# Performance work log

Hardware: AMD Instinct MI355X
Metric: run time of the kernel (lower is better)

## Reference

```python
"""Hybrid decoder trunk: 4 layers of an interleaved + parallel hybrid with Hymba-style meta tokens.

Even layers: RG-LRU (Griffin) and chunked gated linear attention (GLA) run as parallel head
groups behind one combined input projection and one output projection. Odd layers: multi-head
latent attention (DeepSeek-V3 MLA) with a decoupled rotary key. Every branch is gated
Mamba-block style by a SiLU path of its own width. Pre-RMSNorm, plain residual adds, final RMSNorm.

Inputs : x (BATCH, SEQ, D_MODEL) float32, positions (BATCH, SEQ) int32, learned parameters.
Output : (BATCH, SEQ, D_MODEL); the 16 prepended meta tokens are dropped.
"""
import jax, jax.numpy as jnp
from jax import lax
import numpy as np

D_MODEL = 1024
BATCH = 8
SEQ = 2048
DEPTH = 4

N_META = 16
EPS = 1e-6
RNN_WIDTH = D_MODEL
RNN_BLOCKS = 8
RNN_BLOCK = RNN_WIDTH // RNN_BLOCKS
CONV_WIDTH = 4
RGLRU_C = 8.0
GLA_HEADS = 4
GLA_DK = D_MODEL // 2 // GLA_HEADS
GLA_DV = D_MODEL // GLA_HEADS
GLA_GATE_RANK = 16
GLA_TAU = 16.0
GLA_CHUNK = 64
MLA_HEADS = 16
MLA_NOPE = 64
MLA_ROPE = 32
MLA_V = 64
MLA_Q_RANK = D_MODEL // 2
MLA_KV_RANK = D_MODEL // 4
ROPE_BASE = 10000.0
Q_BLOCK = 128

N_AB = (DEPTH + 1) // 2
N_C = DEPTH // 2

EVEN_SPLITS = (RNN_WIDTH, RNN_WIDTH, GLA_HEADS * GLA_DK, GLA_HEADS * GLA_DK,
               GLA_HEADS * GLA_DV, GLA_GATE_RANK, GLA_HEADS * GLA_DV)
EVEN_IN = sum(EVEN_SPLITS)
EVEN_MIX = RNN_WIDTH + GLA_HEADS * GLA_DV
ODD_SPLITS = (MLA_Q_RANK, MLA_KV_RANK, MLA_ROPE, MLA_HEADS * MLA_V)
ODD_IN = sum(ODD_SPLITS)
ODD_MIX = MLA_HEADS * MLA_V


def _split(t, sizes):
    idx = np.cumsum(sizes)[:-1].tolist()
    return jnp.split(t, idx, axis=-1)


def rmsnorm(x, g):
    xf = x.astype(jnp.float32)
    y = xf * lax.rsqrt(jnp.mean(xf * xf, axis=-1, keepdims=True) + EPS)
    return (y * g.astype(jnp.float32)).astype(x.dtype)


def apply_rope(x, cos, sin):
    xf = x.astype(jnp.float32)
    x1, x2 = jnp.split(xf, 2, axis=-1)
    return jnp.concatenate([x1 * cos - x2 * sin, x2 * cos + x1 * sin], axis=-1).astype(x.dtype)


def causal_conv(x, w, b):
    T = x.shape[1]
    xp = jnp.pad(x, ((0, 0), (CONV_WIDTH - 1, 0), (0, 0)))
    y = xp[:, 0:T] * w[0]
    for k in range(1, CONV_WIDTH):
        y = y + xp[:, k:k + T] * w[k]
    return y + b


def rglru(x, gate_a_w, gate_a_b, gate_x_w, gate_x_b, lam):
    B, T, _ = x.shape
    xf = x.astype(jnp.float32)
    xb = xf.reshape(B, T, RNN_BLOCKS, RNN_BLOCK)
    r = jax.nn.sigmoid(jnp.einsum('btgi,gij->btgj', xb, gate_a_w.astype(jnp.float32)).reshape(B, T, RNN_WIDTH)
                       + gate_a_b.astype(jnp.float32))
    i = jax.nn.sigmoid(jnp.einsum('btgi,gij->btgj', xb, gate_x_w.astype(jnp.float32)).reshape(B, T, RNN_WIDTH)
                       + gate_x_b.astype(jnp.float32))
    log_a = -RGLRU_C * r * jax.nn.softplus(-lam.astype(jnp.float32))
    a = jnp.exp(log_a)
    u = jnp.sqrt(-jnp.expm1(2.0 * log_a)) * (i * xf)

    def combine(e1, e2):
        a1, b1 = e1
        a2, b2 = e2
        return a1 * a2, a2 * b1 + b2

    _, h = lax.associative_scan(combine, (a, u), axis=1)
    return h.astype(x.dtype)


def gla_chunked(q, k, v, log_alpha):
    B, T, H, DK = q.shape
    DV = v.shape[-1]
    dtype = v.dtype
    pad = (-N_META) % GLA_CHUNK
    padf = lambda t: jnp.pad(t.astype(jnp.float32), ((0, 0), (pad, 0), (0, 0), (0, 0)))
    q, k, v, la = padf(q), padf(k), padf(v), padf(log_alpha)
    Tp = T + pad
    N = Tp // GLA_CHUNK

    def chunks(t):
        return t.reshape(B, N, GLA_CHUNK, H, t.shape[-1]).transpose(1, 0, 3, 2, 4)

    q, k, v, la = chunks(q), chunks(k), chunks(v), chunks(la)
    b = jnp.cumsum(la, axis=3)
    b_last = b[:, :, :, -1:, :]
    q_dec = q * jnp.exp(b)
    k_inv = k * jnp.exp(-b)
    k_end = k * jnp.exp(b_last - b)
    causal = jnp.tril(jnp.ones((GLA_CHUNK, GLA_CHUNK), dtype=bool))
    s = jnp.where(causal, jnp.einsum('nbhcd,nbhsd->nbhcs', q_dec, k_inv), 0.0)
    o_intra = jnp.einsum('nbhcs,nbhse->nbhce', s, v)

    def step(S, inp):
        qd, ke, vv, bl = inp
        o = jnp.einsum('bhcd,bhde->bhce', qd, S)
        S = jnp.exp(bl)[:, :, 0, :, None] * S + jnp.einsum('bhcd,bhce->bhde', ke, vv)
        return S, o

    S0 = jnp.zeros((B, H, DK, DV), jnp.float32)
    _, o_inter = lax.scan(step, S0, (q_dec, k_end, v, b_last))
    o = (o_intra + o_inter).transpose(1, 0, 3, 2, 4).reshape(B, Tp, H, DV)[:, pad:]
    return o.astype(dtype)


def ab_mixer(h, w_in, conv_w, conv_b, gate_a_w, gate_a_b, gate_x_w, gate_x_b, lam,
             alpha_w, alpha_b, gla_norm, w_out):
    B, T, _ = h.shape
    xa, ga, q, k, v, ad, gb = _split(h @ w_in, EVEN_SPLITS)
    ya = rglru(causal_conv(xa, conv_w, conv_b), gate_a_w, gate_a_b, gate_x_w, gate_x_b, lam)
    ya = ya * jax.nn.silu(ga)
    q = q.reshape(B, T, GLA_HEADS, GLA_DK) * (GLA_DK ** -0.5)
    k = k.reshape(B, T, GLA_HEADS, GLA_DK)
    v = v.reshape(B, T, GLA_HEADS, GLA_DV)
    log_alpha = jax.nn.log_sigmoid((ad @ alpha_w + alpha_b).astype(jnp.float32)) / GLA_TAU
    log_alpha = log_alpha.reshape(B, T, GLA_HEADS, GLA_DK)
    ob = rmsnorm(gla_chunked(q, k, v, log_alpha), gla_norm).reshape(B, T, GLA_HEADS * GLA_DV)
    ob = ob * jax.nn.silu(gb)
    return jnp.concatenate([ya, ob], axis=-1) @ w_out


def causal_mla_attention(q_nope, q_rope, k_nope, k_rope, v):
    T = q_nope.shape[1]
    Tp = -(-T // Q_BLOCK) * Q_BLOCK
    padt = lambda t: jnp.pad(t, ((0, 0), (0, Tp - T)) + ((0, 0),) * (t.ndim - 2))
    q_nope, q_rope, k_nope, k_rope, v = map(padt, (q_nope, q_rope, k_nope, k_rope, v))
    scale = (MLA_NOPE + MLA_ROPE) ** -0.5
    outs = []
    for n in range(Tp // Q_BLOCK):
        q0, q1 = n * Q_BLOCK, (n + 1) * Q_BLOCK
        s = (jnp.einsum('bqhd,bkhd->bhqk', q_nope[:, q0:q1], k_nope[:, :q1])
             + jnp.einsum('bqhr,bkr->bhqk', q_rope[:, q0:q1], k_rope[:, :q1]))
        s = s.astype(jnp.float32) * scale
        qi = jnp.arange(q0, q1)[:, None]
        ki = jnp.arange(q1)[None, :]
        s = jnp.where(ki <= qi, s, -jnp.inf)
        p = jax.nn.softmax(s, axis=-1).astype(v.dtype)
        outs.append(jnp.einsum('bhqk,bkhd->bqhd', p, v[:, :q1]))
    return jnp.concatenate(outs, axis=1)[:, :T]


def mla_mixer(h, w_in, q_norm, w_q_up, kv_norm, w_kv_up, w_out, cos, sin):
    B, T, _ = h.shape
    cq, ckv, k_rope, gate = _split(h @ w_in, ODD_SPLITS)
    q = (rmsnorm(cq, q_norm) @ w_q_up).reshape(B, T, MLA_HEADS, MLA_NOPE + MLA_ROPE)
    q_nope, q_rope = q[..., :MLA_NOPE], q[..., MLA_NOPE:]
    kv = (rmsnorm(ckv, kv_norm) @ w_kv_up).reshape(B, T, MLA_HEADS, MLA_NOPE + MLA_V)
    k_nope, v = kv[..., :MLA_NOPE], kv[..., MLA_NOPE:]
    q_rope = apply_rope(q_rope, cos[:, :, None, :], sin[:, :, None, :])
    k_rope = apply_rope(k_rope, cos, sin)
    o = causal_mla_attention(q_nope, q_rope, k_nope, k_rope, v).reshape(B, T, ODD_MIX)
    return (o * jax.nn.silu(gate)) @ w_out


def setup_inputs(seed: int = 0) -> dict:
    key = jax.random.key(seed)
    ks = iter(jax.random.split(key, 32))
    nrm = lambda shape, scale: jax.random.normal(next(ks), shape, jnp.float32) * scale
    u = jax.random.uniform(next(ks), (N_AB, RNN_WIDTH), jnp.float32, 0.9, 0.999)
    s = u ** (1.0 / RGLRU_C)
    lam = jnp.log(s) - jnp.log1p(-s)
    return {
        "x": nrm((BATCH, SEQ, D_MODEL), 1.0),
        "positions": jnp.broadcast_to(jnp.arange(SEQ, dtype=jnp.int32)[None], (BATCH, SEQ)),
        "meta_tokens": nrm((N_META, D_MODEL), 1.0),
        "ab_norm": 1.0 + nrm((N_AB, D_MODEL), 0.1),
        "ab_w_in": nrm((N_AB, D_MODEL, EVEN_IN), D_MODEL ** -0.5),
        "ab_conv_w": nrm((N_AB, CONV_WIDTH, RNN_WIDTH), CONV_WIDTH ** -0.5),
        "ab_conv_b": nrm((N_AB, RNN_WIDTH), 0.01),
        "ab_gate_a_w": nrm((N_AB, RNN_BLOCKS, RNN_BLOCK, RNN_BLOCK), RNN_BLOCK ** -0.5),
        "ab_gate_a_b": nrm((N_AB, RNN_WIDTH), 0.01),
        "ab_gate_x_w": nrm((N_AB, RNN_BLOCKS, RNN_BLOCK, RNN_BLOCK), RNN_BLOCK ** -0.5),
        "ab_gate_x_b": nrm((N_AB, RNN_WIDTH), 0.01),
        "ab_lru_lambda": lam,
        "ab_alpha_w": nrm((N_AB, GLA_GATE_RANK, GLA_HEADS * GLA_DK), GLA_GATE_RANK ** -0.5),
        "ab_alpha_b": nrm((N_AB, GLA_HEADS * GLA_DK), 0.1),
        "ab_gla_norm": 1.0 + nrm((N_AB, GLA_DV), 0.1),
        "ab_w_out": nrm((N_AB, EVEN_MIX, D_MODEL), EVEN_MIX ** -0.5),
        "c_norm": 1.0 + nrm((N_C, D_MODEL), 0.1),
        "c_w_in": nrm((N_C, D_MODEL, ODD_IN), D_MODEL ** -0.5),
        "c_q_norm": 1.0 + nrm((N_C, MLA_Q_RANK), 0.1),
        "c_w_q_up": nrm((N_C, MLA_Q_RANK, MLA_HEADS * (MLA_NOPE + MLA_ROPE)), MLA_Q_RANK ** -0.5),
        "c_kv_norm": 1.0 + nrm((N_C, MLA_KV_RANK), 0.1),
        "c_w_kv_up": nrm((N_C, MLA_KV_RANK, MLA_HEADS * (MLA_NOPE + MLA_V)), MLA_KV_RANK ** -0.5),
        "c_w_out": nrm((N_C, ODD_MIX, D_MODEL), ODD_MIX ** -0.5),
        "final_norm": 1.0 + nrm((D_MODEL,), 0.1),
    }


def reference(x, positions, meta_tokens, ab_norm, ab_w_in, ab_conv_w, ab_conv_b, ab_gate_a_w,
              ab_gate_a_b, ab_gate_x_w, ab_gate_x_b, ab_lru_lambda, ab_alpha_w, ab_alpha_b,
              ab_gla_norm, ab_w_out, c_norm, c_w_in, c_q_norm, c_w_q_up, c_kv_norm, c_w_kv_up,
              c_w_out, final_norm):
    B = x.shape[0]
    meta = jnp.broadcast_to(meta_tokens.astype(x.dtype)[None], (B, N_META, D_MODEL))
    h = jnp.concatenate([meta, x], axis=1)
    meta_pos = jnp.broadcast_to(jnp.arange(N_META, dtype=positions.dtype)[None], (B, N_META))
    pos = jnp.concatenate([meta_pos, positions + N_META], axis=1)
    inv_freq = ROPE_BASE ** (-jnp.arange(0, MLA_ROPE, 2, dtype=jnp.float32) / MLA_ROPE)
    ang = pos.astype(jnp.float32)[..., None] * inv_freq
    cos, sin = jnp.cos(ang), jnp.sin(ang)
    for layer in range(DEPTH):
        j = layer // 2
        if layer % 2 == 0:
            h = h + ab_mixer(rmsnorm(h, ab_norm[j]), ab_w_in[j], ab_conv_w[j], ab_conv_b[j],
                             ab_gate_a_w[j], ab_gate_a_b[j], ab_gate_x_w[j], ab_gate_x_b[j],
                             ab_lru_lambda[j], ab_alpha_w[j], ab_alpha_b[j], ab_gla_norm[j],
                             ab_w_out[j])
        else:
            h = h + mla_mixer(rmsnorm(h, c_norm[j]), c_w_in[j], c_q_norm[j], c_w_q_up[j],
                              c_kv_norm[j], c_w_kv_up[j], c_w_out[j], cos, sin)
    h = rmsnorm(h, final_norm)
    return h[:, N_META:]
```

## Files before the change

### kernel.hip

```cpp
#include <hip/hip_runtime.h>
#include <hip/hip_cooperative_groups.h>
#include <cstdio>
#include <cmath>
namespace cg = cooperative_groups;

typedef unsigned short bf16_t;
typedef short bf16x8 __attribute__((ext_vector_type(8)));
typedef float f32x4 __attribute__((ext_vector_type(4)));
typedef unsigned u32x4 __attribute__((ext_vector_type(4)));
typedef unsigned u32x2 __attribute__((ext_vector_type(2)));

constexpr int T_ = 2064;
constexpr int M_ = 8 * T_;
constexpr int TP_ = 2112;
constexpr float EPS_ = 1e-6f;
constexpr int SMEM_BYTES = 75776;
constexpr float QSCALE_MLA = 0.10206207261596575f * 1.4426950408889634f;

constexpr size_t W_PER_J = 11796480;
constexpr size_t W_IN_E = 0, W_OUT_E = 5373952, W_IN_O = 7471104, W_Q = 9437184, W_KV = 10223616, W_O = 10747904;

struct Params {
  const float* x; const int* positions; const float* meta;
  const float *ab_norm, *ab_w_in, *ab_conv_w, *ab_conv_b, *ab_gate_a_w, *ab_gate_a_b, *ab_gate_x_w, *ab_gate_x_b,
// ... 27 lines not shown
  unsigned char* r = b;
  w.XA = (bf16_t*)r; r += (size_t)M_ * 2048;
  w.GA = (bf16_t*)r; r += (size_t)M_ * 2048;
  w.Q = (bf16_t*)r; r += (size_t)M_ * 1024;
  w.K = (bf16_t*)r; r += (size_t)M_ * 1024;
  w.V = (bf16_t*)r; r += (size_t)M_ * 2048;
  w.GB = (bf16_t*)r; r += (size_t)M_ * 2048;
  w.AD = (bf16_t*)r; r += (size_t)M_ * 32;
  w.SSQ = (float*)r; r += (size_t)M_ * 128;
  w.BL = (float*)r; r += (size_t)8 * 4 * 33 * 128 * 4;
  r = b;
  w.CQ = (bf16_t*)r; r += (size_t)M_ * 1024;
  w.CKV = (bf16_t*)r; r += (size_t)M_ * 512;
  w.GATE = (bf16_t*)r; r += (size_t)M_ * 2048;
  w.KR = (bf16_t*)r; r += (size_t)M_ * 64;
  w.QB = (bf16_t*)r; r += (size_t)M_ * 3072;
  w.KN = (bf16_t*)r; r += (size_t)M_ * 2048;
  w.VT = (bf16_t*)r; r += (size_t)128 * 64 * TP_ * 2;
  w.W = (bf16_t*)opaque_ptr((unsigned char*)p.out);
  return w;
}

__device__ __forceinline__ unsigned cvt_pk_bf16(float lo, float hi) {
  unsigned r; asm("v_cvt_pk_bf16_f32 %0, %1, %2" : "=v"(r) : "v"(lo), "v"(hi)); return r;
}
__device__ __forceinline__ float bf2f(bf16_t v) { return __uint_as_float(((unsigned)v) << 16); }
__device__ __forceinline__ float bflo(unsigned v) { return __uint_as_float(v << 16); }
__device__ __forceinline__ float bfhi(unsigned v) { return __uint_as_float(v & 0xffff0000u); }
__device__ __forceinline__ bf16_t f2bf(float f) { return (bf16_t)(cvt_pk_bf16(f, 0.f) & 0xffffu); }
__device__ __forceinline__ float sigmoidf_(float x) { return __builtin_amdgcn_rcpf(1.f + __expf(-x)); }
__device__ __forceinline__ float siluf_(float x) { return x * __builtin_amdgcn_rcpf(1.f + __expf(-x)); }
__device__ __forceinline__ bf16x8 as_bf16x8(u32x4 v) { return __builtin_bit_cast(bf16x8, v); }
__device__ __forceinline__ int opaque_tid() { int t = threadIdx.x; asm volatile("" : "+v"(t)); return t; }
__device__ __forceinline__ int xcd_bid(int bid) { const int gpx = gridDim.x >> 3; return (bid & 7) * gpx + (bid >> 3); }
__device__ __forceinline__ int opaque_bid() { int t = blockIdx.x; asm volatile("" : "+s"(t)); return t; }
#define MFMA16(a, b, c) __builtin_amdgcn_mfma_f32_16x16x32_bf16((a), (b), (c), 0, 0, 0)

__shared__ __attribute__((aligned(16))) unsigned char smem[SMEM_BYTES + 16];

#define XB_TMO      128
#define XB_XCNT(j)  (256  + 64 * (j))
#define XB_XSUB(j)  (1280 + 64 * (j))
#define XB_XGEN(j)  (2304 + 64 * (j))
#define XB_TOP      3328
#define XB_TOPGEN   3392
#define XCD_BAR_WORDS 3456
#define XB_SPIN_CAP (1u << 18)
// ... 140 lines not shown
  }
  for (size_t idx = gtid; idx < (size_t)M_ * 16; idx += gsz) {
    const int row = (int)(idx >> 4), i = (int)(idx & 15);
    const int b = row / T_, t = row - b * T_;
    const int pos = t < 16 ? t : p.positions[b * 2048 + (t - 16)] + 16;
    const float angf = (float)pos * p.inv_freq[i];
    const double rev = (double)angf * 0.15915494309189533577;
    const float fr = (float)(rev - rint(rev));
    ws.ROPE[idx] = make_float2(__builtin_amdgcn_cosf(fr), __builtin_amdgcn_sinf(fr));
  }
}

#ifndef REP_GEMM
#define REP_GEMM 1
#endif
#ifndef REP_ATTN
#define REP_ATTN 1
#endif
#ifndef REP_E2
#define REP_E2 1
#endif
enum { EPI_E1 = 0, EPI_O1 = 1, EPI_Q = 2, EPI_KV = 3, EPI_RES = 4 };

template <int EPI>
__device__ __forceinline__ void gemm_epilogue(const WS& ws, const f32x4 (&acc)[4][4], const float (&rs)[4], int tok0, int n0,
                                              int wm, int wn, int lr, int lq, bool dry) {
  const int tokw = tok0 + wn * 64 + lr;
  const int nw = n0 + wm * 64;
  if (EPI == EPI_E1) {
    bf16_t* dst; int ld, c;
    if (n0 < 1024) { dst = ws.XA; ld = 1024; c = n0; }
    else if (n0 < 2048) { dst = ws.GA; ld = 1024; c = n0 - 1024; }
    else if (n0 < 2560) { dst = ws.Q; ld = 512; c = n0 - 2048; }
    else if (n0 < 3072) { dst = ws.K; ld = 512; c = n0 - 2560; }
    else if (n0 < 4096) { dst = ws.V; ld = 1024; c = n0 - 3072; }
    else if (n0 < 5120) { dst = ws.GB; ld = 1024; c = n0 - 4096; }
    else { dst = ws.AD; ld = 16; c = 0; }
    const bool isad = n0 >= 5120;
#pragma unroll
    for (int ni = 0; ni < 4; ++ni) {
      if (isad && (wm != 0 || ni != 0)) continue;
#pragma unroll
      for (int ti = 0; ti < 4; ++ti) {
        const f32x4 v = acc[ni][ti] * rs[ti];
        u32x2 pk; pk.x = cvt_pk_bf16(v[0], v[1]); pk.y = cvt_pk_bf16(v[2], v[3]);
        *(u32x2*)(dst + (size_t)(tokw + ti * 16) * ld + c + wm * 64 + ni * 16 + 4 * lq) = pk;
      }
    }
  } else if (EPI == EPI_O1) {
    if (n0 < 1792) {
      bf16_t* dst; int ld, c;
      if (n0 < 512) { dst = ws.CQ; ld = 512; c = n0; }
      else if (n0 < 768) { dst = ws.CKV; ld = 256; c = n0 - 512; }
      else { dst = ws.GATE; ld = 1024; c = n0 - 768; }
#pragma unroll
      for (int ni = 0; ni < 4; ++ni)
#pragma unroll
        for (int ti = 0; ti < 4; ++ti) {
          const f32x4 v = acc[ni][ti] * rs[ti];
          u32x2 pk; pk.x = cvt_pk_bf16(v[0], v[1]); pk.y = cvt_pk_bf16(v[2], v[3]);
          *(u32x2*)(dst + (size_t)(tokw + ti * 16) * ld + c + wm * 64 + ni * 16 + 4 * lq) = pk;
        }
    } else if (wm == 0) {
#pragma unroll
      for (int ti = 0; ti < 4; ++ti) {
        const int tok = tokw + ti * 16;
        const f32x4 x1 = acc[0][ti] * rs[ti], x2 = acc[1][ti] * rs[ti];
        float o1[4], o2[4];
#pragma unroll
        for (int jj = 0; jj < 4; ++jj) {
          const float2 cs = ws.ROPE[(size_t)tok * 16 + 4 * lq + jj];
          o1[jj] = x1[jj] * cs.x - x2[jj] * cs.y;
          o2[jj] = x2[jj] * cs.x + x1[jj] * cs.y;
        }
        u32x2 pk; pk.x = cvt_pk_bf16(o1[0], o1[1]); pk.y = cvt_pk_bf16(o1[2], o1[3]);
        *(u32x2*)(ws.KR + (size_t)tok * 32 + 4 * lq) = pk;
        pk.x = cvt_pk_bf16(o2[0], o2[1]); pk.y = cvt_pk_bf16(o2[2], o2[3]);
        *(u32x2*)(ws.KR + (size_t)tok * 32 + 16 + 4 * lq) = pk;
      }
    }
  } else if (EPI == EPI_Q) {
#pragma unroll
    for (int ni = 0; ni < 4; ++ni)
#pragma unroll
      for (int ti = 0; ti < 4; ++ti) {
        const f32x4 v = acc[ni][ti] * rs[ti];
        u32x2 pk; pk.x = cvt_pk_bf16(v[0], v[1]); pk.y = cvt_pk_bf16(v[2], v[3]);
        *(u32x2*)(ws.QB + (size_t)(tokw + ti * 16) * 1536 + nw + ni * 16 + 4 * lq) = pk;
      }
  } else if (EPI == EPI_KV) {
    const int hd = nw >> 7;
    const bool isv = (nw & 127) >= 64;
    if (!isv) {
#pragma unroll
      for (int ni = 0; ni < 4; ++ni)
#pragma unroll
        for (int ti = 0; ti < 4; ++ti) {
          const f32x4 v = acc[ni][ti] * rs[ti];
          u32x2 pk; pk.x = cvt_pk_bf16(v[0], v[1]); pk.y = cvt_pk_bf16(v[2], v[3]);
          *(u32x2*)(ws.KN + (size_t)(tokw + ti * 16) * 1024 + hd * 64 + ni * 16 + 4 * lq) = pk;
        }
    } else {
#pragma unroll
      for (int ti = 0; ti < 4; ++ti) {
        const int tok = tokw + ti * 16;
        const int b = tok / T_, t = tok - b * T_;
        bf16_t* vb = ws.VT + ((size_t)(b * 16 + hd) * 64) * TP_ + t;
#pragma unroll
        for (int ni = 0; ni < 4; ++ni) {
          const f32x4 v = acc[ni][ti] * rs[ti];
#pragma unroll
          for (int jj = 0; jj < 4; ++jj) vb[(size_t)(ni * 16 + 4 * lq + jj) * TP_] = f2bf(v[jj]);
        }
      }
    }
  } else {
#pragma unroll
    for (int ni = 0; ni < 4; ++ni)
#pragma unroll
      for (int ti = 0; ti < 4; ++ti) {
        const size_t off = (size_t)(tokw + ti * 16) * 1024 + nw + ni * 16 + 4 * lq;
        const u32x2 hi = *(const u32x2*)(ws.HHI + off), lo = *(const u32x2*)(ws.HLO + off);
        const float h0 = bflo(hi.x) + bflo(lo.x) + acc[ni][ti][0], h1 = bfhi(hi.x) + bfhi(lo.x) + acc[ni][ti][1];
        const float h2 = bflo(hi.y) + bflo(lo.y) + acc[ni][ti][2], h3 = bfhi(hi.y) + bfhi(lo.y) + acc[ni][ti][3];
        u32x2 nh; nh.x = cvt_pk_bf16(h0, h1); nh.y = cvt_pk_bf16(h2, h3);
        u32x2 nl; nl.x = cvt_pk_bf16(h0 - bflo(nh.x), h1 - bfhi(nh.x)); nl.y = cvt_pk_bf16(h2 - bflo(nh.y), h3 - bfhi(nh.y));
        if (!dry) { *(u32x2*)(ws.HHI + off) = nh; *(u32x2*)(ws.HLO + off) = nl; }
      }
  }
}

__device__ __forceinline__ float sumsq8(bf16x8 v) {
  const u32x4 u = __builtin_bit_cast(u32x4, v);
  float s = 0.f, t;
  t = bflo(u.x); s += t * t; t = bfhi(u.x); s += t * t; t = bflo(u.y); s += t * t; t = bfhi(u.y); s += t * t;
  t = bflo(u.z); s += t * t; t = bfhi(u.z); s += t * t; t = bflo(u.w); s += t * t; t = bfhi(u.w); s += t * t;
  return s;
}
__device__ __forceinline__ void tile_of(int pos, int ntn, int& mt, int& nt) {
  const int full = 128 * ntn;
  if (pos < full) { const int panel = pos / (8 * ntn); const int rem = pos - panel * 8 * ntn; nt = rem >> 3; mt = panel * 8 + (rem & 7); }
  else { mt = 128; nt = pos - full; }
}
template <bool RS, int EPI>
__device__ __forceinline__ void gemm_stream(const WS& ws, const bf16_t* A0, const bf16_t* A1, int lda, int ktsplit, int kstride,
                                            const bf16_t* __restrict__ W, int K, float invK, int ntn, int ntiles, int bid, bool dry) {
  unsigned char* As = smem;
  unsigned char* Bs = smem + 32768;
  const int tid = opaque_tid(), lane = tid & 63, w = tid >> 6, wm = w >> 1, wn = w & 1, lr = lane & 15, lq = lane >> 4;
  const int G = gridDim.x;
  const int nk = K >> 6;
  if (bid < ntiles) {
    const int my_tiles = (ntiles - 1 - bid) / G + 1;
    const int last_id = bid + (my_tiles - 1) * G;
    const int S = my_tiles * nk;
    f32x4 acc[4][4];
#pragma unroll
    for (int a = 0; a < 4; ++a)
#pragma unroll
      for (int b = 0; b < 4; ++b) acc[a][b] = (f32x4){0.f, 0.f, 0.f, 0.f};
    u32x4 ra0[4], rb0[4], ra1[4], rb1[4];
    float ss[4] = {0.f, 0.f, 0.f, 0.f};
    int l_id = bid, l_kt = 0, c_id = bid, c_kt = 0, st_kt = 0;
    float* rsl = (float*)(smem + 65536);
    const int srow = tid >> 3;
    const int soff = srow * 128 + (((tid & 7) ^ (srow & 7)) << 4);

    auto issue = [&](u32x4 (&ra)[4], u32x4 (&rb)[4]) {
      const int idc = l_id < last_id ? l_id : last_id;
      int mt, nt; tile_of(idc, ntn, mt, nt);
      const bf16_t* A = (l_kt < ktsplit) ? A0 : A1;
      const int kk = (l_kt < ktsplit) ? l_kt : l_kt - ktsplit;
      const bf16_t* ap = A + (size_t)(mt * 128 + srow) * lda + kk * kstride + (tid & 7) * 8;
      const bf16_t* wp = W + (size_t)(nt * 128 + srow) * K + l_kt * 64 + (tid & 7) * 8;
#pragma unroll
      for (int i = 0; i < 4; ++i) {
        ra[i] = *(const u32x4*)(ap + (size_t)i * 32 * lda);
        rb[i] = *(const u32x4*)(wp + (size_t)i * 32 * K);
      }
      if (++l_kt == nk) { l_kt = 0; l_id += G; }
    };
    auto store = [&](const u32x4 (&ra)[4], const u32x4 (&rb)[4], int buf) {
#pragma unroll
      for (int i = 0; i < 4; ++i) {
        if (RS) ss[i] += sumsq8(__builtin_bit_cast(bf16x8, ra[i]));
        *(u32x4*)(As + buf * 16384 + i * 4096 + soff) = ra[i];
        *(u32x4*)(Bs + buf * 16384 + i * 4096 + soff) = rb[i];
      }
      if (RS) {
        if (++st_kt == nk) {
          st_kt = 0;
#pragma unroll
          for (int i = 0; i < 4; ++i) {
            float t = ss[i];
            t += __shfl_xor(t, 1); t += __shfl_xor(t, 2); t += __shfl_xor(t, 4);
            if ((tid & 7) == 0) rsl[srow + 32 * i] = rsqrtf(t * invK + EPS_);
            ss[i] = 0.f;
          }
        }
      }
    };
    auto compute = [&](int buf) {
      const unsigned char* Ab = As + buf * 16384 + (wn * 64 + lr) * 128;
      const unsigned char* Bb = Bs + buf * 16384 + (wm * 64 + lr) * 128;
#pragma unroll
      for (int ks = 0; ks < 2; ++ks) {
        const int sw = ((ks * 4 + lq) ^ (lr & 7)) << 4;
        bf16x8 wf[4], xf[4];
#pragma unroll
        for (int i = 0; i < 4; ++i) {
          wf[i] = *(const bf16x8*)(Bb + i * 2048 + sw);
          xf[i] = *(const bf16x8*)(Ab + i * 2048 + sw);
        }
#pragma unroll
        for (int ni = 0; ni < 4; ++ni)
#pragma unroll
          for (int ti = 0; ti < 4; ++ti) acc[ni][ti] = MFMA16(wf[ni], xf[ti], acc[ni][ti]);
      }
    };
    auto tile_end = [&]() {
      float rs[4] = {1.f, 1.f, 1.f, 1.f};
      if (RS) {
#pragma unroll
        for (int ti = 0; ti < 4; ++ti) rs[ti] = rsl[wn * 64 + ti * 16 + lr];
      }
      int mt, nt; tile_of(c_id, ntn, mt, nt);
      gemm_epilogue<EPI>(ws, acc, rs, mt * 128, nt * 128, wm, wn, lr, lq, dry);
#pragma unroll
      for (int a = 0; a < 4; ++a)
#pragma unroll
        for (int b = 0; b < 4; ++b) acc[a][b] = (f32x4){0.f, 0.f, 0.f, 0.f};
      c_id += G;
    };

    issue(ra0, rb0);
    issue(ra1, rb1);
    store(ra0, rb0, 0);
    __syncthreads();
#pragma unroll 1
    for (int s = 0; s < S; s += 2) {
      issue(ra0, rb0);
      compute(0);
      store(ra1, rb1, 1);
      __syncthreads();
      issue(ra1, rb1);
      compute(1);
      c_kt += 2;
      if (c_kt == nk) { c_kt = 0; tile_end(); }
      store(ra0, rb0, 0);
      __syncthreads();
    }
  }
  __syncthreads();
}

template <bool RS, int EPI>
__device__ __forceinline__ void gemm_glds(const WS& ws, const bf16_t* A0, const bf16_t* A1, int lda, int ktsplit, int kstride,
                                          const bf16_t* __restrict__ W, int K, float invK, int ntn, int ntiles, int bid, bool dry) {
  unsigned char* As = smem;
  unsigned char* Bs = smem + 32768;
  const int tid = opaque_tid(), lane = tid & 63, w = tid >> 6, wm = w >> 1, wn = w & 1, lr = lane & 15, lq = lane >> 4;
  const int G = gridDim.x;
  const int nk = K >> 6;
  if (bid < ntiles) {
    const int my_tiles = (ntiles - 1 - bid) / G + 1;
    const int S = my_tiles * nk;
    f32x4 acc[4][4];
#pragma unroll
    for (int a = 0; a < 4; ++a)
#pragma unroll
      for (int b = 0; b < 4; ++b) acc[a][b] = (f32x4){0.f, 0.f, 0.f, 0.f};
    float ss[4] = {0.f, 0.f, 0.f, 0.f};
    int l_id = bid, l_kt = 0, c_id = bid, c_kt = 0;
    const int lrow = lane >> 3;
    const int lc = (lane & 7) ^ lrow;
    auto issue = [&](int buf) {
      int mt, nt; tile_of(l_id, ntn, mt, nt);
      const bf16_t* A = (l_kt < ktsplit) ? A0 : A1;
      const int kk = (l_kt < ktsplit) ? l_kt : l_kt - ktsplit;
      const bf16_t* ap = A + (size_t)(mt * 128 + w * 32 + lrow) * lda + kk * kstride + lc * 8;
      const bf16_t* wp = W + (size_t)(nt * 128 + w * 32 + lrow) * K + l_kt * 64 + lc * 8;
      unsigned char* la = As + buf * 16384 + w * 4096 + lane * 16;
      unsigned char* lb = Bs + buf * 16384 + w * 4096 + lane * 16;
#pragma unroll
      for (int i = 0; i < 4; ++i) {
        __builtin_amdgcn_global_load_lds((const unsigned*)(ap + (size_t)i * 8 * lda), (unsigned*)(la + i * 1024), 16, 0, 0);
        __builtin_amdgcn_global_load_lds((const unsigned*)(wp + (size_t)i * 8 * K), (unsigned*)(lb + i * 1024), 16, 0, 0);
      }
      if (++l_kt == nk) { l_kt = 0; l_id += G; }
    };
    auto compute = [&](int buf) {
      const unsigned char* Ab = As + buf * 16384 + (wn * 64 + lr) * 128;
      const unsigned char* Bb = Bs + buf * 16384 + (wm * 64 + lr) * 128;
#pragma unroll
      for (int ks = 0; ks < 2; ++ks) {
        const int sw = ((ks * 4 + lq) ^ (lr & 7)) << 4;
        bf16x8 wf[4], xf[4];
#pragma unroll
        for (int i = 0; i < 4; ++i) {
          wf[i] = *(const bf16x8*)(Bb + i * 2048 + sw);
          xf[i] = *(const bf16x8*)(Ab + i * 2048 + sw);
        }
        if (RS) {
#pragma unroll
          for (int i = 0; i < 4; ++i) ss[i] += sumsq8(xf[i]);
        }
#pragma unroll
        for (int ni = 0; ni < 4; ++ni)
#pragma unroll
          for (int ti = 0; ti < 4; ++ti) acc[ni][ti] = MFMA16(wf[ni], xf[ti], acc[ni][ti]);
      }
    };
    auto tile_end = [&]() {
      float rs[4] = {1.f, 1.f, 1.f, 1.f};
      if (RS) {
#pragma unroll
        for (int ti = 0; ti < 4; ++ti) {
          float t = ss[ti];
          t += __shfl_xor(t, 16); t += __shfl_xor(t, 32);
          rs[ti] = rsqrtf(t * invK + EPS_);
          ss[ti] = 0.f;
        }
      }
      int mt, nt; tile_of(c_id, ntn, mt, nt);
      gemm_epilogue<EPI>(ws, acc, rs, mt * 128, nt * 128, wm, wn, lr, lq, dry);
#pragma unroll
      for (int a = 0; a < 4; ++a)
#pragma unroll
        for (int b = 0; b < 4; ++b) acc[a][b] = (f32x4){0.f, 0.f, 0.f, 0.f};
      c_id += G;
    };
    issue(0);
#pragma unroll 1
    for (int s = 0; s < S; ++s) {
      asm volatile("s_waitcnt vmcnt(0)" ::: "memory");
      __builtin_amdgcn_s_barrier();
      asm volatile("" ::: "memory");
      if (s + 1 < S) issue((s + 1) & 1);
      compute(s & 1);
      if (++c_kt == nk) { c_kt = 0; tile_end(); }
    }
  }
  __syncthreads();
}

__device__ __forceinline__ void gla_decay_unit(const Params& p, const WS& ws, int j, int u) {
  const int c = u % 33; const int bh = u / 33; const int hd = bh & 3, b = bh >> 2;
  bf16_t* Qs = (bf16_t*)smem;
  bf16_t* Ks = Qs + 64 * 136;
  float* ADs = (float*)(smem + 2 * 64 * 136 * 2);
  float* HT = ADs + 64 * 16;
  const int tid = opaque_tid();
  const int tbase = 64 * c - 48;
#pragma unroll
  for (int i = 0; i < 4; ++i) {
    const int ci = tid + 256 * i; const int row = ci >> 4, ch = ci & 15; const int t = tbase + row;
    u32x4 qv = (u32x4){0, 0, 0, 0}, kv = (u32x4){0, 0, 0, 0};
    if (t >= 0) {
      qv = *(const u32x4*)(ws.Q + (size_t)(b * T_ + t) * 512 + hd * 128 + ch * 8);
      kv = *(const u32x4*)(ws.K + (size_t)(b * T_ + t) * 512 + hd * 128 + ch * 8);
    }
    *(u32x4*)(Qs + row * 136 + ch * 8) = qv;
    *(u32x4*)(Ks + row * 136 + ch * 8) = kv;
// ... 558 lines not shown
}

__global__ void __launch_bounds__(256, 2) fwd_megakernel(Params p) {
  cg::grid_group grid = cg::this_grid();
  if (p.inv_freq[0] < 0.f) grid.sync();
  volatile LAS unsigned* xst = (volatile LAS unsigned*)(smem + SMEM_BYTES);
  if (threadIdx.x == 0) { xst[0] = 0u; xst[1] = 0u; xst[2] = 0u; xst[3] = 0u; }
  __syncthreads();
  const XcdBarrier xb = xcd_barrier_post((unsigned*)(p.ws + BAR_OFF), xst);
  {
    const WS ws = make_ws(p);
    phase_prologue(p, ws);
  }
  xcd_barrier(xb);
#pragma unroll 1
  for (int layer = 0; layer < 4; ++layer) {
    const int j = layer >> 1;
    if ((layer & 1) == 0) {
      {
        const WS ws = make_ws(p);
        const bf16_t* wb = ws.W + (size_t)j * W_PER_J;
#pragma unroll 1
        for (int rep = 0; rep < REP_GEMM; ++rep)
          gemm_stream<true, EPI_E1>(ws, ws.HHI, nullptr, 1024, 1 << 30, 64, wb + W_IN_E, 1024, 1.f / 1024.f, 41, 129 * 41, xcd_bid(opaque_bid()), false);
      }
      xcd_barrier(xb);
      {
        const WS ws = make_ws(p);
#pragma unroll 1
        for (int u = opaque_bid(); u < 8 * 4 * 33; u += gridDim.x) gla_decay_unit(p, ws, j, u);
      }
      xcd_barrier(xb);
      {
#pragma unroll 1
        for (int rep = 0; rep < REP_E2; ++rep)
#pragma unroll 1
        for (int u = opaque_bid(); u < 512; u += gridDim.x) {
          if (u >= 256) { const WS ws = make_ws(p); rglru_unit(p, ws, j, u - 256, rep < REP_E2 - 1); }
          else { const WS ws = make_ws(p); gla_unit(p, ws, u, rep < REP_E2 - 1); }
        }
      }
      xcd_barrier(xb);
      {
        const WS ws = make_ws(p);
        phase_gla_norm(p, ws, j);
      }
      xcd_barrier(xb);
      {
        const WS ws = make_ws(p);
        const bf16_t* wb = ws.W + (size_t)j * W_PER_J;
#pragma unroll 1
        for (int rep = 0; rep < REP_GEMM; ++rep)
          gemm_stream<false, EPI_RES>(ws, ws.GA, ws.V, 1024, 16, 64, wb + W_OUT_E, 2048, 0.f, 8, 129 * 8, xcd_bid(opaque_bid()), rep < REP_GEMM - 1);
      }
      xcd_barrier(xb);
    } else {
      {
        const WS ws = make_ws(p);
        const bf16_t* wb = ws.W + (size_t)j * W_PER_J;
#pragma unroll 1
        for (int rep = 0; rep < REP_GEMM; ++rep)
          gemm_stream<true, EPI_O1>(ws, ws.HHI, nullptr, 1024, 1 << 30, 64, wb + W_IN_O, 1024, 1.f / 1024.f, 15, 129 * 15, xcd_bid(opaque_bid()), false);
      }
      xcd_barrier(xb);
      {
        const WS ws = make_ws(p);
        const bf16_t* wb = ws.W + (size_t)j * W_PER_J;
#pragma unroll 1
        for (int rep = 0; rep < REP_GEMM; ++rep) {
          gemm_stream<true, EPI_Q>(ws, ws.CQ, nullptr, 512, 1 << 30, 64, wb + W_Q, 512, 1.f / 512.f, 12, 129 * 12, xcd_bid(opaque_bid()), false);
          gemm_stream<true, EPI_KV>(ws, ws.CKV, nullptr, 256, 1 << 30, 64, wb + W_KV, 256, 1.f / 256.f, 16, 129 * 16, xcd_bid((opaque_bid() + (int)(gridDim.x >> 1)) % (int)gridDim.x), false);
        }
      }
      xcd_barrier(xb);
      {
        const WS ws = make_ws(p);
#pragma unroll 1
        for (int rep = 0; rep < REP_ATTN; ++rep)
#pragma unroll 1
        for (int r = 0, b0 = opaque_bid(); r * (int)gridDim.x < 17 * 128; ++r) {
          const int u = r * (int)gridDim.x + ((r & 1) ? (int)gridDim.x - 1 - b0 : b0);
          if (u < 17 * 128) attn_unit(ws, u, rep < REP_ATTN - 1);
          __syncthreads();
        }
      }
      xcd_barrier(xb);
      {
        const WS ws = make_ws(p);
        const bf16_t* wb = ws.W + (size_t)j * W_PER_J;
#pragma unroll 1
        for (int rep = 0; rep < REP_GEMM; ++rep)
          gemm_stream<false, EPI_RES>(ws, ws.QB, nullptr, 1536, 1 << 30, 96, wb + W_O, 1024, 0.f, 8, 129 * 8, xcd_bid(opaque_bid()), rep < REP_GEMM - 1);
      }
      xcd_barrier(xb);
    }
  }
  {
    const WS ws = make_ws(p);
    phase_final(p, ws);
  }
}

extern "C" void kernel_launch(void* const* d_in, const int* in_sizes, int n_in, void* d_out, int out_size, void* d_ws,
                              size_t ws_size, hipStream_t stream) {
  static int grid_blocks = 0;
  if (!grid_blocks) {
    int dev = 0, cus = 0, per_cu = 0;
    hipGetDevice(&dev);
    hipDeviceGetAttribute(&cus, hipDeviceAttributeMultiprocessorCount, dev);
    hipOccupancyMaxActiveBlocksPerMultiprocessor(&per_cu, fwd_megakernel, 256, 0);
    if (per_cu < 1) per_cu = 1;
    if (per_cu > 2) per_cu = 2;
    grid_blocks = cus * per_cu;
  }
  Params p{};
// ... 17 lines not shown
```

Before: 2.593 ms.

## Use 129-row M tiles for residual GEMMs to drop the tail tile row

The residual output GEMMs move from 128-row M tiles with a separate 129th tail tile row to 129-row tiles. The extra row is carried as a fifth MFMA column fragment loaded by one thread row, so there are 128×8 tiles instead of 129×8 and the ragged tail pass disappears. Other changes: bf16 packing now goes through the compiler's vector conversion instead of inline asm, the epilogue scaling is wrapped in asm barriers, and the unused global_load_lds GEMM variant is removed. The cost is a fifth of extra MFMA work per tile (most of the fifth fragment's results are discarded), more registers, and a sched_barrier that may hurt instruction interleaving.

```diff
diff --git a/kernel.hip b/kernel.hip
--- a/kernel.hip
+++ b/kernel.hip
@@ -73,7 +73,17 @@
 }
 
 __device__ __forceinline__ unsigned cvt_pk_bf16(float lo, float hi) {
-  unsigned r; asm("v_cvt_pk_bf16_f32 %0, %1, %2" : "=v"(r) : "v"(lo), "v"(hi)); return r;
+  typedef float f32x2_t __attribute__((ext_vector_type(2)));
+  typedef __bf16 bf16x2_t __attribute__((ext_vector_type(2)));
+  const f32x2_t v = {lo, hi};
+  const bf16x2_t r = __builtin_convertvector(v, bf16x2_t);
+  return __builtin_bit_cast(unsigned, r);
+}
+__device__ __forceinline__ f32x4 scale4(f32x4 a, float r) {
+  asm volatile("" : "+v"(r));
+  float x0 = a[0] * r, x1 = a[1] * r, x2 = a[2] * r, x3 = a[3] * r;
+  asm volatile("" : "+v"(x0), "+v"(x1), "+v"(x2), "+v"(x3));
+  return (f32x4){x0, x1, x2, x3};
 }
 __device__ __forceinline__ float bf2f(bf16_t v) { return __uint_as_float(((unsigned)v) << 16); }
 __device__ __forceinline__ float bflo(unsigned v) { return __uint_as_float(v << 16); }
@@ -260,10 +270,11 @@
 #endif
 enum { EPI_E1 = 0, EPI_O1 = 1, EPI_Q = 2, EPI_KV = 3, EPI_RES = 4 };
 
-template <int EPI>
-__device__ __forceinline__ void gemm_epilogue(const WS& ws, const f32x4 (&acc)[4][4], const float (&rs)[4], int tok0, int n0,
+template <int EPI, int TI>
+__device__ __forceinline__ void gemm_epilogue(const WS& ws, const f32x4 (&acc)[4][TI], const float (&rs)[TI], int tok0, int n0,
                                               int wm, int wn, int lr, int lq, bool dry) {
-  const int tokw = tok0 + wn * 64 + lr;
+  auto tokr = [&](int ti) { return tok0 + (ti < 4 ? wn * 64 + ti * 16 : 128 + wn * 16) + lr; };
+  auto okr = [&](int ti) { return ti < 4 || (wn == 0 && lr == 0); };
   const int nw = n0 + wm * 64;
   if (EPI == EPI_E1) {
     bf16_t* dst; int ld, c;
@@ -279,10 +290,10 @@
     for (int ni = 0; ni < 4; ++ni) {
       if (isad && (wm != 0 || ni != 0)) continue;
 #pragma unroll
-      for (int ti = 0; ti < 4; ++ti) {
-        const f32x4 v = acc[ni][ti] * rs[ti];
+      for (int ti = 0; ti < TI; ++ti) {
+        const f32x4 v = scale4(acc[ni][ti], rs[ti]);
         u32x2 pk; pk.x = cvt_pk_bf16(v[0], v[1]); pk.y = cvt_pk_bf16(v[2], v[3]);
-        *(u32x2*)(dst + (size_t)(tokw + ti * 16) * ld + c + wm * 64 + ni * 16 + 4 * lq) = pk;
+        if (okr(ti)) *(u32x2*)(dst + (size_t)tokr(ti) * ld + c + wm * 64 + ni * 16 + 4 * lq) = pk;
       }
     }
   } else if (EPI == EPI_O1) {
@@ -294,16 +305,16 @@
 #pragma unroll
       for (int ni = 0; ni < 4; ++ni)
 #pragma unroll
-        for (int ti = 0; ti < 4; ++ti) {
-          const f32x4 v = acc[ni][ti] * rs[ti];
+        for (int ti = 0; ti < TI; ++ti) {
+          const f32x4 v = scale4(acc[ni][ti], rs[ti]);
           u32x2 pk; pk.x = cvt_pk_bf16(v[0], v[1]); pk.y = cvt_pk_bf16(v[2], v[3]);
-          *(u32x2*)(dst + (size_t)(tokw + ti * 16) * ld + c + wm * 64 + ni * 16 + 4 * lq) = pk;
+          if (okr(ti)) *(u32x2*)(dst + (size_t)tokr(ti) * ld + c + wm * 64 + ni * 16 + 4 * lq) = pk;
         }
     } else if (wm == 0) {
 #pragma unroll
-      for (int ti = 0; ti < 4; ++ti) {
-        const int tok = tokw + ti * 16;
-        const f32x4 x1 = acc[0][ti] * rs[ti], x2 = acc[1][ti] * rs[ti];
+      for (int ti = 0; ti < TI; ++ti) {
+        const int tok = tokr(ti);
+        const f32x4 x1 = scale4(acc[0][ti], rs[ti]), x2 = scale4(acc[1][ti], rs[ti]);
         float o1[4], o2[4];
 #pragma unroll
         for (int jj = 0; jj < 4; ++jj) {
@@ -321,10 +332,10 @@
 #pragma unroll
     for (int ni = 0; ni < 4; ++ni)
 #pragma unroll
-      for (int ti = 0; ti < 4; ++ti) {
-        const f32x4 v = acc[ni][ti] * rs[ti];
+      for (int ti = 0; ti < TI; ++ti) {
+        const f32x4 v = scale4(acc[ni][ti], rs[ti]);
         u32x2 pk; pk.x = cvt_pk_bf16(v[0], v[1]); pk.y = cvt_pk_bf16(v[2], v[3]);
-        *(u32x2*)(ws.QB + (size_t)(tokw + ti * 16) * 1536 + nw + ni * 16 + 4 * lq) = pk;
+        if (okr(ti)) *(u32x2*)(ws.QB + (size_t)tokr(ti) * 1536 + nw + ni * 16 + 4 * lq) = pk;
       }
   } else if (EPI == EPI_KV) {
     const int hd = nw >> 7;
@@ -333,22 +344,22 @@
 #pragma unroll
       for (int ni = 0; ni < 4; ++ni)
 #pragma unroll
-        for (int ti = 0; ti < 4; ++ti) {
-          const f32x4 v = acc[ni][ti] * rs[ti];
+        for (int ti = 0; ti < TI; ++ti) {
+          const f32x4 v = scale4(acc[ni][ti], rs[ti]);
           u32x2 pk; pk.x = cvt_pk_bf16(v[0], v[1]); pk.y = cvt_pk_bf16(v[2], v[3]);
-          *(u32x2*)(ws.KN + (size_t)(tokw + ti * 16) * 1024 + hd * 64 + ni * 16 + 4 * lq) = pk;
+          if (okr(ti)) *(u32x2*)(ws.KN + (size_t)tokr(ti) * 1024 + hd * 64 + ni * 16 + 4 * lq) = pk;
         }
     } else {
 #pragma unroll
-      for (int ti = 0; ti < 4; ++ti) {
-        const int tok = tokw + ti * 16;
+      for (int ti = 0; ti < TI; ++ti) {
+        const int tok = tokr(ti);
         const int b = tok / T_, t = tok - b * T_;
         bf16_t* vb = ws.VT + ((size_t)(b * 16 + hd) * 64) * TP_ + t;
 #pragma unroll
         for (int ni = 0; ni < 4; ++ni) {
-          const f32x4 v = acc[ni][ti] * rs[ti];
-#pragma unroll
-          for (int jj = 0; jj < 4; ++jj) vb[(size_t)(ni * 16 + 4 * lq + jj) * TP_] = f2bf(v[jj]);
+          const f32x4 v = scale4(acc[ni][ti], rs[ti]);
+#pragma unroll
+          for (int jj = 0; jj < 4; ++jj) if (okr(ti)) vb[(size_t)(ni * 16 + 4 * lq + jj) * TP_] = f2bf(v[jj]);
         }
       }
     }
@@ -356,8 +367,9 @@
 #pragma unroll
     for (int ni = 0; ni < 4; ++ni)
 #pragma unroll
-      for (int ti = 0; ti < 4; ++ti) {
-        const size_t off = (size_t)(tokw + ti * 16) * 1024 + nw + ni * 16 + 4 * lq;
+      for (int ti = 0; ti < TI; ++ti) {
+        if (!okr(ti)) continue;
+        const size_t off = (size_t)tokr(ti) * 1024 + nw + ni * 16 + 4 * lq;
         const u32x2 hi = *(const u32x2*)(ws.HHI + off), lo = *(const u32x2*)(ws.HLO + off);
         const float h0 = bflo(hi.x) + bflo(lo.x) + acc[ni][ti][0], h1 = bfhi(hi.x) + bfhi(lo.x) + acc[ni][ti][1];
         const float h2 = bflo(hi.y) + bflo(lo.y) + acc[ni][ti][2], h3 = bfhi(hi.y) + bfhi(lo.y) + acc[ni][ti][3];
@@ -380,11 +392,17 @@
   if (pos < full) { const int panel = pos / (8 * ntn); const int rem = pos - panel * 8 * ntn; nt = rem >> 3; mt = panel * 8 + (rem & 7); }
   else { mt = 128; nt = pos - full; }
 }
-template <bool RS, int EPI>
+template <bool RS, int EPI, int TI>
 __device__ __forceinline__ void gemm_stream(const WS& ws, const bf16_t* A0, const bf16_t* A1, int lda, int ktsplit, int kstride,
                                             const bf16_t* __restrict__ W, int K, float invK, int ntn, int ntiles, int bid, bool dry) {
+  constexpr int BM = (TI == 5) ? 129 : 128;
+  constexpr int ASTG = 16384;
   unsigned char* As = smem;
-  unsigned char* Bs = smem + 32768;
+  unsigned char* Bs = smem + 2 * ASTG;
+  float* rsl = (float*)(smem + 65536);
+  int xbase = 66048;
+  asm volatile("" : "+v"(xbase));
+  unsigned char* Ax0 = smem + xbase;
   const int tid = opaque_tid(), lane = tid & 63, w = tid >> 6, wm = w >> 1, wn = w & 1, lr = lane & 15, lq = lane >> 4;
   const int G = gridDim.x;
   const int nk = K >> 6;
@@ -392,191 +410,111 @@
     const int my_tiles = (ntiles - 1 - bid) / G + 1;
     const int last_id = bid + (my_tiles - 1) * G;
     const int S = my_tiles * nk;
-    f32x4 acc[4][4];
+    f32x4 acc[4][TI];
 #pragma unroll
     for (int a = 0; a < 4; ++a)
 #pragma unroll
-      for (int b = 0; b < 4; ++b) acc[a][b] = (f32x4){0.f, 0.f, 0.f, 0.f};
+      for (int b = 0; b < TI; ++b) acc[a][b] = (f32x4){0.f, 0.f, 0.f, 0.f};
     u32x4 ra0[4], rb0[4], ra1[4], rb1[4];
-    float ss[4] = {0.f, 0.f, 0.f, 0.f};
+    u32x4 rx0 = (u32x4){0u, 0u, 0u, 0u}, rx1 = (u32x4){0u, 0u, 0u, 0u};
+    float ss[5] = {0.f, 0.f, 0.f, 0.f, 0.f};
     int l_id = bid, l_kt = 0, c_id = bid, c_kt = 0, st_kt = 0;
-    float* rsl = (float*)(smem + 65536);
     const int srow = tid >> 3;
     const int soff = srow * 128 + (((tid & 7) ^ (srow & 7)) << 4);
 
-    auto issue = [&](u32x4 (&ra)[4], u32x4 (&rb)[4]) {
+    auto issue = [&](u32x4 (&ra)[4], u32x4 (&rb)[4], u32x4& rx) {
       const int idc = l_id < last_id ? l_id : last_id;
       int mt, nt; tile_of(idc, ntn, mt, nt);
       const bf16_t* A = (l_kt < ktsplit) ? A0 : A1;
       const int kk = (l_kt < ktsplit) ? l_kt : l_kt - ktsplit;
-      const bf16_t* ap = A + (size_t)(mt * 128 + srow) * lda + kk * kstride + (tid & 7) * 8;
+      const bf16_t* ap = A + (size_t)(mt * BM + srow) * lda + kk * kstride + (tid & 7) * 8;
       const bf16_t* wp = W + (size_t)(nt * 128 + srow) * K + l_kt * 64 + (tid & 7) * 8;
 #pragma unroll
       for (int i = 0; i < 4; ++i) {
         ra[i] = *(const u32x4*)(ap + (size_t)i * 32 * lda);
         rb[i] = *(const u32x4*)(wp + (size_t)i * 32 * K);
       }
+      if (TI == 5) { if (srow == 0) rx = *(const u32x4*)(ap + (size_t)128 * lda); }
       if (++l_kt == nk) { l_kt = 0; l_id += G; }
     };
-    auto store = [&](const u32x4 (&ra)[4], const u32x4 (&rb)[4], int buf) {
+    auto store = [&](const u32x4 (&ra)[4], const u32x4 (&rb)[4], const u32x4& rx, int buf) {
 #pragma unroll
       for (int i = 0; i < 4; ++i) {
         if (RS) ss[i] += sumsq8(__builtin_bit_cast(bf16x8, ra[i]));
-        *(u32x4*)(As + buf * 16384 + i * 4096 + soff) = ra[i];
+        *(u32x4*)(As + buf * ASTG + i * 4096 + soff) = ra[i];
         *(u32x4*)(Bs + buf * 16384 + i * 4096 + soff) = rb[i];
+      }
+      if (TI == 5) {
+        if (RS) ss[4] += sumsq8(__builtin_bit_cast(bf16x8, rx));
+        if (srow == 0) *(u32x4*)(Ax0 + buf * 128 + ((tid & 7) << 4)) = rx;
       }
       if (RS) {
         if (++st_kt == nk) {
           st_kt = 0;
 #pragma unroll
-          for (int i = 0; i < 4; ++i) {
+          for (int i = 0; i < TI; ++i) {
             float t = ss[i];
             t += __shfl_xor(t, 1); t += __shfl_xor(t, 2); t += __shfl_xor(t, 4);
-            if ((tid & 7) == 0) rsl[srow + 32 * i] = rsqrtf(t * invK + EPS_);
+            if ((tid & 7) == 0 && i < 4) rsl[srow + 32 * i] = rsqrtf(t * invK + EPS_);
             ss[i] = 0.f;
           }
         }
       }
     };
     auto compute = [&](int buf) {
-      const unsigned char* Ab = As + buf * 16384 + (wn * 64 + lr) * 128;
+      const unsigned char* Ab = As + buf * ASTG + (wn * 64 + lr) * 128;
+      const unsigned char* Ax = Ax0 + buf * 128;
       const unsigned char* Bb = Bs + buf * 16384 + (wm * 64 + lr) * 128;
 #pragma unroll
       for (int ks = 0; ks < 2; ++ks) {
+        if (TI == 5 && ks == 1) __builtin_amdgcn_sched_barrier(0);
         const int sw = ((ks * 4 + lq) ^ (lr & 7)) << 4;
-        bf16x8 wf[4], xf[4];
+        bf16x8 wf[4], xf[TI];
 #pragma unroll
         for (int i = 0; i < 4; ++i) {
           wf[i] = *(const bf16x8*)(Bb + i * 2048 + sw);
           xf[i] = *(const bf16x8*)(Ab + i * 2048 + sw);
         }
+        if (TI == 5) xf[TI - 1] = *(const bf16x8*)(Ax + ((ks * 4 + lq) << 4));
 #pragma unroll
         for (int ni = 0; ni < 4; ++ni)
 #pragma unroll
-          for (int ti = 0; ti < 4; ++ti) acc[ni][ti] = MFMA16(wf[ni], xf[ti], acc[ni][ti]);
+          for (int ti = 0; ti < TI; ++ti) acc[ni][ti] = MFMA16(wf[ni], xf[ti], acc[ni][ti]);
       }
     };
     auto tile_end = [&]() {
-      float rs[4] = {1.f, 1.f, 1.f, 1.f};
+      float rs[TI];
+#pragma unroll
+      for (int ti = 0; ti < TI; ++ti) rs[ti] = 1.f;
       if (RS) {
 #pragma unroll
-        for (int ti = 0; ti < 4; ++ti) rs[ti] = rsl[wn * 64 + ti * 16 + lr];
+        for (int ti = 0; ti < TI; ++ti) rs[ti] = rsl[(ti < 4 ? wn * 64 + ti * 16 : 0) + lr];
       }
       int mt, nt; tile_of(c_id, ntn, mt, nt);
-      gemm_epilogue<EPI>(ws, acc, rs, mt * 128, nt * 128, wm, wn, lr, lq, dry);
+      gemm_epilogue<EPI, TI>(ws, acc, rs, mt * BM, nt * 128, wm, wn, lr, lq, dry);
 #pragma unroll
       for (int a = 0; a < 4; ++a)
 #pragma unroll
-        for (int b = 0; b < 4; ++b) acc[a][b] = (f32x4){0.f, 0.f, 0.f, 0.f};
+        for (int b = 0; b < TI; ++b) acc[a][b] = (f32x4){0.f, 0.f, 0.f, 0.f};
       c_id += G;
     };
 
-    issue(ra0, rb0);
-    issue(ra1, rb1);
-    store(ra0, rb0, 0);
+    issue(ra0, rb0, rx0);
+    issue(ra1, rb1, rx1);
+    store(ra0, rb0, rx0, 0);
     __syncthreads();
 #pragma unroll 1
     for (int s = 0; s < S; s += 2) {
-      issue(ra0, rb0);
+      issue(ra0, rb0, rx0);
       compute(0);
-      store(ra1, rb1, 1);
+      store(ra1, rb1, rx1, 1);
       __syncthreads();
-      issue(ra1, rb1);
+      issue(ra1, rb1, rx1);
       compute(1);
       c_kt += 2;
       if (c_kt == nk) { c_kt = 0; tile_end(); }
-      store(ra0, rb0, 0);
+      store(ra0, rb0, rx0, 0);
       __syncthreads();
-    }
-  }
-  __syncthreads();
-}
-
-template <bool RS, int EPI>
-__device__ __forceinline__ void gemm_glds(const WS& ws, const bf16_t* A0, const bf16_t* A1, int lda, int ktsplit, int kstride,
-                                          const bf16_t* __restrict__ W, int K, float invK, int ntn, int ntiles, int bid, bool dry) {
-  unsigned char* As = smem;
-  unsigned char* Bs = smem + 32768;
-  const int tid = opaque_tid(), lane = tid & 63, w = tid >> 6, wm = w >> 1, wn = w & 1, lr = lane & 15, lq = lane >> 4;
-  const int G = gridDim.x;
-  const int nk = K >> 6;
-  if (bid < ntiles) {
-    const int my_tiles = (ntiles - 1 - bid) / G + 1;
-    const int S = my_tiles * nk;
-    f32x4 acc[4][4];
-#pragma unroll
-    for (int a = 0; a < 4; ++a)
-#pragma unroll
-      for (int b = 0; b < 4; ++b) acc[a][b] = (f32x4){0.f, 0.f, 0.f, 0.f};
-    float ss[4] = {0.f, 0.f, 0.f, 0.f};
-    int l_id = bid, l_kt = 0, c_id = bid, c_kt = 0;
-    const int lrow = lane >> 3;
-    const int lc = (lane & 7) ^ lrow;
-    auto issue = [&](int buf) {
-      int mt, nt; tile_of(l_id, ntn, mt, nt);
-      const bf16_t* A = (l_kt < ktsplit) ? A0 : A1;
-      const int kk = (l_kt < ktsplit) ? l_kt : l_kt - ktsplit;
-      const bf16_t* ap = A + (size_t)(mt * 128 + w * 32 + lrow) * lda + kk * kstride + lc * 8;
-      const bf16_t* wp = W + (size_t)(nt * 128 + w * 32 + lrow) * K + l_kt * 64 + lc * 8;
-      unsigned char* la = As + buf * 16384 + w * 4096 + lane * 16;
-      unsigned char* lb = Bs + buf * 16384 + w * 4096 + lane * 16;
-#pragma unroll
-      for (int i = 0; i < 4; ++i) {
-        __builtin_amdgcn_global_load_lds((const unsigned*)(ap + (size_t)i * 8 * lda), (unsigned*)(la + i * 1024), 16, 0, 0);
-        __builtin_amdgcn_global_load_lds((const unsigned*)(wp + (size_t)i * 8 * K), (unsigned*)(lb + i * 1024), 16, 0, 0);
-      }
-      if (++l_kt == nk) { l_kt = 0; l_id += G; }
-    };
-    auto compute = [&](int buf) {
-      const unsigned char* Ab = As + buf * 16384 + (wn * 64 + lr) * 128;
-      const unsigned char* Bb = Bs + buf * 16384 + (wm * 64 + lr) * 128;
-#pragma unroll
-      for (int ks = 0; ks < 2; ++ks) {
-        const int sw = ((ks * 4 + lq) ^ (lr & 7)) << 4;
-        bf16x8 wf[4], xf[4];
-#pragma unroll
-        for (int i = 0; i < 4; ++i) {
-          wf[i] = *(const bf16x8*)(Bb + i * 2048 + sw);
-          xf[i] = *(const bf16x8*)(Ab + i * 2048 + sw);
-        }
-        if (RS) {
-#pragma unroll
-          for (int i = 0; i < 4; ++i) ss[i] += sumsq8(xf[i]);
-        }
-#pragma unroll
-        for (int ni = 0; ni < 4; ++ni)
-#pragma unroll
-          for (int ti = 0; ti < 4; ++ti) acc[ni][ti] = MFMA16(wf[ni], xf[ti], acc[ni][ti]);
-      }
-    };
-    auto tile_end = [&]() {
-      float rs[4] = {1.f, 1.f, 1.f, 1.f};
-      if (RS) {
-#pragma unroll
-        for (int ti = 0; ti < 4; ++ti) {
-          float t = ss[ti];
-          t += __shfl_xor(t, 16); t += __shfl_xor(t, 32);
-          rs[ti] = rsqrtf(t * invK + EPS_);
-          ss[ti] = 0.f;
-        }
-      }
-      int mt, nt; tile_of(c_id, ntn, mt, nt);
-      gemm_epilogue<EPI>(ws, acc, rs, mt * 128, nt * 128, wm, wn, lr, lq, dry);
-#pragma unroll
-      for (int a = 0; a < 4; ++a)
-#pragma unroll
-        for (int b = 0; b < 4; ++b) acc[a][b] = (f32x4){0.f, 0.f, 0.f, 0.f};
-      c_id += G;
-    };
-    issue(0);
-#pragma unroll 1
-    for (int s = 0; s < S; ++s) {
-      asm volatile("s_waitcnt vmcnt(0)" ::: "memory");
-      __builtin_amdgcn_s_barrier();
-      asm volatile("" ::: "memory");
-      if (s + 1 < S) issue((s + 1) & 1);
-      compute(s & 1);
-      if (++c_kt == nk) { c_kt = 0; tile_end(); }
     }
   }
   __syncthreads();
@@ -1181,7 +1119,7 @@
         const bf16_t* wb = ws.W + (size_t)j * W_PER_J;
 #pragma unroll 1
         for (int rep = 0; rep < REP_GEMM; ++rep)
-          gemm_stream<true, EPI_E1>(ws, ws.HHI, nullptr, 1024, 1 << 30, 64, wb + W_IN_E, 1024, 1.f / 1024.f, 41, 129 * 41, xcd_bid(opaque_bid()), false);
+          gemm_stream<true, EPI_E1, 4>(ws, ws.HHI, nullptr, 1024, 1 << 30, 64, wb + W_IN_E, 1024, 1.f / 1024.f, 41, 129 * 41, xcd_bid(opaque_bid()), false);
       }
       xcd_barrier(xb);
       {
@@ -1210,7 +1148,7 @@
         const bf16_t* wb = ws.W + (size_t)j * W_PER_J;
 #pragma unroll 1
         for (int rep = 0; rep < REP_GEMM; ++rep)
-          gemm_stream<false, EPI_RES>(ws, ws.GA, ws.V, 1024, 16, 64, wb + W_OUT_E, 2048, 0.f, 8, 129 * 8, xcd_bid(opaque_bid()), rep < REP_GEMM - 1);
+          gemm_stream<false, EPI_RES, 5>(ws, ws.GA, ws.V, 1024, 16, 64, wb + W_OUT_E, 2048, 0.f, 8, 128 * 8, xcd_bid(opaque_bid()), rep < REP_GEMM - 1);
       }
       xcd_barrier(xb);
     } else {
@@ -1219,7 +1157,7 @@
         const bf16_t* wb = ws.W + (size_t)j * W_PER_J;
 #pragma unroll 1
         for (int rep = 0; rep < REP_GEMM; ++rep)
-          gemm_stream<true, EPI_O1>(ws, ws.HHI, nullptr, 1024, 1 << 30, 64, wb + W_IN_O, 1024, 1.f / 1024.f, 15, 129 * 15, xcd_bid(opaque_bid()), false);
+          gemm_stream<true, EPI_O1, 4>(ws, ws.HHI, nullptr, 1024, 1 << 30, 64, wb + W_IN_O, 1024, 1.f / 1024.f, 15, 129 * 15, xcd_bid(opaque_bid()), false);
       }
       xcd_barrier(xb);
       {
@@ -1227,8 +1165,8 @@
         const bf16_t* wb = ws.W + (size_t)j * W_PER_J;
 #pragma unroll 1
         for (int rep = 0; rep < REP_GEMM; ++rep) {
-          gemm_stream<true, EPI_Q>(ws, ws.CQ, nullptr, 512, 1 << 30, 64, wb + W_Q, 512, 1.f / 512.f, 12, 129 * 12, xcd_bid(opaque_bid()), false);
-          gemm_stream<true, EPI_KV>(ws, ws.CKV, nullptr, 256, 1 << 30, 64, wb + W_KV, 256, 1.f / 256.f, 16, 129 * 16, xcd_bid((opaque_bid() + (int)(gridDim.x >> 1)) % (int)gridDim.x), false);
+          gemm_stream<true, EPI_Q, 4>(ws, ws.CQ, nullptr, 512, 1 << 30, 64, wb + W_Q, 512, 1.f / 512.f, 12, 129 * 12, xcd_bid(opaque_bid()), false);
+          gemm_stream<true, EPI_KV, 4>(ws, ws.CKV, nullptr, 256, 1 << 30, 64, wb + W_KV, 256, 1.f / 256.f, 16, 129 * 16, xcd_bid((opaque_bid() + (int)(gridDim.x >> 1)) % (int)gridDim.x), false);
         }
       }
       xcd_barrier(xb);
@@ -1249,7 +1187,7 @@
         const bf16_t* wb = ws.W + (size_t)j * W_PER_J;
 #pragma unroll 1
         for (int rep = 0; rep < REP_GEMM; ++rep)
-          gemm_stream<false, EPI_RES>(ws, ws.QB, nullptr, 1536, 1 << 30, 96, wb + W_O, 1024, 0.f, 8, 129 * 8, xcd_bid(opaque_bid()), rep < REP_GEMM - 1);
+          gemm_stream<false, EPI_RES, 5>(ws, ws.QB, nullptr, 1536, 1 << 30, 96, wb + W_O, 1024, 0.f, 8, 128 * 8, xcd_bid(opaque_bid()), rep < REP_GEMM - 1);
       }
       xcd_barrier(xb);
     }
```

Result: no change. 2.578 ms (-0.6%).
